# Kernel optimization log

Measured on AMD Instinct MI355X. Metric: run time of the kernel, lower is better.

The kernel has to match this reference:

```python
"""One inference step of a 4-layer chunk-causal hybrid streaming encoder trunk.

Layer i uses token mixer (i mod 2): even layers = multi-head latent attention (MLA,
DeepSeek-V3 style, low-rank q and kv compression plus a decoupled shared rotary key),
odd layers = multi-scale causal pooling mixer (PoolFormer style, windows 2/4/8/16 over
four channel groups). Every layer is followed by a gated ConvFFN (causal depthwise
conv, width 3, between up-projection and SiLU gate). Sandwich RMSNorm around every
sub-layer; the post-norm output is added to the residual.

Inputs:
  x_prompt    (BATCH, SEQ, D_MODEL)            first SEQ frames of BATCH new streams
  x_sample    (DEC_BATCH, DEC_SEQ, D_MODEL)    next frames of DEC_BATCH running streams
  cache_ckv   (N_MLA_LAYERS, DEC_BATCH, PAST_LEN, KV_LORA)   normalised kv latents
  cache_krope (N_MLA_LAYERS, DEC_BATCH, PAST_LEN, D_ROPE)    rotated shared keys
  state_pool  (N_POOL_LAYERS, DEC_BATCH, POOL_HIST, D_MODEL) last 15 normed pooler inputs
  state_conv  (DEPTH, DEC_BATCH, CONV_WIDTH-1, 2*D_FF)       last 2 up-projected FFN rows
  followed by the weights.
Outputs (tuple):
  y_prompt     (BATCH, SEQ, D_MODEL)
  y_sample     (DEC_BATCH, DEC_SEQ, D_MODEL)
  new_ckv_p    (N_MLA_LAYERS, BATCH, SEQ, KV_LORA)
  new_krope_p  (N_MLA_LAYERS, BATCH, SEQ, D_ROPE)
  new_pool_p   (N_POOL_LAYERS, BATCH, POOL_HIST, D_MODEL)
  new_conv_p   (DEPTH, BATCH, CONV_WIDTH-1, 2*D_FF)
  new_ckv_s    (N_MLA_LAYERS, DEC_BATCH, DEC_SEQ, KV_LORA)
  new_krope_s  (N_MLA_LAYERS, DEC_BATCH, DEC_SEQ, D_ROPE)
  new_pool_s   (N_POOL_LAYERS, DEC_BATCH, POOL_HIST, D_MODEL)
  new_conv_s   (DEPTH, DEC_BATCH, CONV_WIDTH-1, 2*D_FF)
"""
import jax, jax.numpy as jnp
from jax import lax

D_MODEL = 2048
BATCH = 8
SEQ = 4096
DEPTH = 4
DEC_BATCH = 32
DEC_SEQ = 16
PAST_LEN = 2048

CHUNK = 64
Q_BLOCK = 128
N_HEADS = 16
Q_LORA = 512
KV_LORA = 512
D_NOPE = 128
D_ROPE = 64
D_V = 128
ROPE_BASE = 10000.0
ATTN_SCALE = (D_NOPE + D_ROPE) ** -0.5
POOL_WINDOWS = (2, 4, 8, 16)
N_POOL_GROUPS = len(POOL_WINDOWS)
POOL_GROUP_DIM = D_MODEL // N_POOL_GROUPS
POOL_HIST = max(POOL_WINDOWS) - 1
D_FF = 5632
CONV_WIDTH = 3
N_MLA_LAYERS = (DEPTH + 1) // 2
N_POOL_LAYERS = DEPTH // 2
EPS = 1e-6


def rms_norm(x, g):
    xf = x.astype(jnp.float32)
    y = xf * lax.rsqrt(jnp.mean(xf * xf, axis=-1, keepdims=True) + EPS)
    return (y * g.astype(jnp.float32)).astype(x.dtype)


def rope(x, pos):
    half = D_ROPE // 2
    inv = ROPE_BASE ** (-jnp.arange(half, dtype=jnp.float32) / half)
    ang = pos[:, None] * inv[None, :]
    shape = (1, pos.shape[0]) + (1,) * (x.ndim - 3) + (half,)
    c = jnp.cos(ang).reshape(shape)
    s = jnp.sin(ang).reshape(shape)
    xf = x.astype(jnp.float32)
    x1, x2 = xf[..., :half], xf[..., half:]
    return jnp.concatenate([x1 * c - x2 * s, x1 * s + x2 * c], axis=-1).astype(x.dtype)


def chunk_mask(qpos, kpos):
    return (kpos // CHUNK)[None, :] <= (qpos // CHUNK)[:, None]


def masked_softmax(s, mask):
    s = s.astype(jnp.float32) * ATTN_SCALE
    s = jnp.where(mask[None, None], s, -jnp.inf)
    return jax.nn.softmax(s, axis=-1)


def mla_project(h, pos, w_dq, q_norm, w_uq, w_dkv, kv_norm):
    B, S, _ = h.shape
    cq = rms_norm(h @ w_dq, q_norm)
    q = (cq @ w_uq).reshape(B, S, N_HEADS, D_NOPE + D_ROPE)
    q_nope = q[..., :D_NOPE]
    q_rope = rope(q[..., D_NOPE:], pos)
    kv = h @ w_dkv
    ckv = rms_norm(kv[..., :KV_LORA], kv_norm)
    kr = rope(kv[..., KV_LORA:], pos)
    return q_nope, q_rope, ckv, kr


def mla_prompt(h, w_dq, q_norm, w_uq, w_dkv, kv_norm, w_uk, w_uv, w_o):
    B, S, _ = h.shape
    pos_i = jnp.arange(S, dtype=jnp.int32)
    q_nope, q_rope, ckv, kr = mla_project(h, pos_i.astype(jnp.float32), w_dq, q_norm, w_uq, w_dkv, kv_norm)
    k_nope = jnp.einsum('bkc,chd->bkhd', ckv, w_uk)
    v = jnp.einsum('bkc,chd->bkhd', ckv, w_uv)
    outs = []
    for j in range(S // Q_BLOCK):
        q0, q1 = j * Q_BLOCK, (j + 1) * Q_BLOCK
        s = (jnp.einsum('bqhd,bkhd->bhqk', q_nope[:, q0:q1], k_nope[:, :q1])
             + jnp.einsum('bqhr,bkr->bhqk', q_rope[:, q0:q1], kr[:, :q1]))
        p = masked_softmax(s, chunk_mask(pos_i[q0:q1], pos_i[:q1])).astype(v.dtype)
        outs.append(jnp.einsum('bhqk,bkhd->bqhd', p, v[:, :q1]))
    o = jnp.concatenate(outs, axis=1).reshape(B, S, N_HEADS * D_V)
    return o @ w_o, ckv, kr


def mla_sample(h, cache_ckv, cache_kr, w_dq, q_norm, w_uq, w_dkv, kv_norm, w_uk, w_uv, w_o):
    B, S, _ = h.shape
    P = cache_ckv.shape[1]
    qpos = P + jnp.arange(S, dtype=jnp.int32)
    kpos = jnp.arange(P + S, dtype=jnp.int32)
    q_nope, q_rope, ckv, kr = mla_project(h, qpos.astype(jnp.float32), w_dq, q_norm, w_uq, w_dkv, kv_norm)
    ckv_all = jnp.concatenate([cache_ckv, ckv], axis=1)
    kr_all = jnp.concatenate([cache_kr, kr], axis=1)
    q_lat = jnp.einsum('bqhd,chd->bqhc', q_nope, w_uk)
    s = (jnp.einsum('bqhc,bkc->bhqk', q_lat, ckv_all)
         + jnp.einsum('bqhr,bkr->bhqk', q_rope, kr_all))
    p = masked_softmax(s, chunk_mask(qpos, kpos)).astype(ckv_all.dtype)
    o_lat = jnp.einsum('bhqk,bkc->bqhc', p, ckv_all)
    o = jnp.einsum('bqhc,chd->bqhd', o_lat, w_uv).reshape(B, S, N_HEADS * D_V)
    return o @ w_o, ckv, kr


def pool_mix(h, hist, pos0, w_pool, scale):
    B, S, D = h.shape
    Hh = hist.shape[1]
    xcat = jnp.concatenate([hist, h], axis=1)
    T = Hh + S
    pos = (pos0 - Hh) + jnp.arange(T, dtype=jnp.float32)
    xg = xcat.astype(jnp.float32).reshape(B, T, N_POOL_GROUPS, POOL_GROUP_DIM)
    cs = jnp.cumsum(xg, axis=1)
    means = []
    for g, w in enumerate(POOL_WINDOWS):
        csg = cs[:, :, g]
        lag = jnp.pad(csg, ((0, 0), (w, 0), (0, 0)))[:, :T]
        cnt = jnp.minimum(jnp.float32(w), pos + 1.0)
        means.append(((csg - lag) / cnt[None, :, None])[:, Hh:])
    mean = jnp.stack(means, axis=2)
    d = (mean - xg[:, Hh:]).astype(h.dtype)
    y = jnp.einsum('bsgc,gcd->bsgd', d, w_pool).reshape(B, S, D) * scale
    return y, xcat[:, T - POOL_HIST:]


def conv_ffn(h, hist, w_up, conv_w, conv_b, w_down):
    S = h.shape[1]
    up = h @ w_up
    upad = jnp.concatenate([hist, up], axis=1)
    c = conv_b
    for k in range(CONV_WIDTH):
        c = c + conv_w[k] * upad[:, k:k + S]
    gate, val = c[..., :D_FF], c[..., D_FF:]
    out = (jax.nn.silu(gate) * val) @ w_down
    return out, upad[:, upad.shape[1] - (CONV_WIDTH - 1):]


def setup_inputs(seed: int = 0) -> dict:
    key = jax.random.key(seed)
    ks = jax.random.split(key, 21)
    f32 = jnp.float32

    def nrm(k, shape, scale=1.0):
        return jax.random.normal(k, shape, f32) * scale

    NM, NP = N_MLA_LAYERS, N_POOL_LAYERS
    return {
        "x_prompt": nrm(ks[0], (BATCH, SEQ, D_MODEL)),
        "x_sample": nrm(ks[1], (DEC_BATCH, DEC_SEQ, D_MODEL)),
        "cache_ckv": nrm(ks[2], (NM, DEC_BATCH, PAST_LEN, KV_LORA)),
        "cache_krope": nrm(ks[3], (NM, DEC_BATCH, PAST_LEN, D_ROPE)),
        "state_pool": nrm(ks[4], (NP, DEC_BATCH, POOL_HIST, D_MODEL)),
        "state_conv": nrm(ks[5], (DEPTH, DEC_BATCH, CONV_WIDTH - 1, 2 * D_FF)),
        "norm_g": 1.0 + nrm(ks[6], (DEPTH, 4, D_MODEL), 0.05),
        "mla_w_dq": nrm(ks[7], (NM, D_MODEL, Q_LORA), D_MODEL ** -0.5),
        "mla_q_norm": 1.0 + nrm(ks[8], (NM, Q_LORA), 0.05),
        "mla_w_uq": nrm(ks[9], (NM, Q_LORA, N_HEADS * (D_NOPE + D_ROPE)), Q_LORA ** -0.5),
        "mla_w_dkv": nrm(ks[10], (NM, D_MODEL, KV_LORA + D_ROPE), D_MODEL ** -0.5),
        "mla_kv_norm": 1.0 + nrm(ks[11], (NM, KV_LORA), 0.05),
        "mla_w_uk": nrm(ks[12], (NM, KV_LORA, N_HEADS, D_NOPE), KV_LORA ** -0.5),
        "mla_w_uv": nrm(ks[13], (NM, KV_LORA, N_HEADS, D_V), KV_LORA ** -0.5),
        "mla_w_o": nrm(ks[14], (NM, N_HEADS * D_V, D_MODEL), (N_HEADS * D_V) ** -0.5),
        "pool_w": nrm(ks[15], (NP, N_POOL_GROUPS, POOL_GROUP_DIM, POOL_GROUP_DIM), POOL_GROUP_DIM ** -0.5),
        "pool_scale": 1.0 + nrm(ks[16], (NP, D_MODEL), 0.1),
        "ffn_w_up": nrm(ks[17], (DEPTH, D_MODEL, 2 * D_FF), D_MODEL ** -0.5),
        "ffn_conv_w": nrm(ks[18], (DEPTH, CONV_WIDTH, 2 * D_FF), CONV_WIDTH ** -0.5),
        "ffn_conv_b": nrm(ks[19], (DEPTH, 2 * D_FF), 0.01),
        "ffn_w_down": nrm(ks[20], (DEPTH, D_FF, D_MODEL), D_FF ** -0.5),
    }


def reference(x_prompt, x_sample, cache_ckv, cache_krope, state_pool, state_conv, norm_g,
              mla_w_dq, mla_q_norm, mla_w_uq, mla_w_dkv, mla_kv_norm, mla_w_uk, mla_w_uv, mla_w_o,
              pool_w, pool_scale, ffn_w_up, ffn_conv_w, ffn_conv_b, ffn_w_down):
    xp, xs = x_prompt, x_sample
    B = xp.shape[0]
    ckv_p, kr_p, ckv_s, kr_s = [], [], [], []
    pool_p, pool_s, conv_p, conv_s = [], [], [], []
    for i in range(DEPTH):
        g = norm_g[i]
        hp = rms_norm(xp, g[0])
        hs = rms_norm(xs, g[0])
        j = i // 2
        if i % 2 == 0:
            w = (mla_w_dq[j], mla_q_norm[j], mla_w_uq[j], mla_w_dkv[j], mla_kv_norm[j],
                 mla_w_uk[j], mla_w_uv[j], mla_w_o[j])
            mp, c_p, r_p = mla_prompt(hp, *w)
            ms, c_s, r_s = mla_sample(hs, cache_ckv[j], cache_krope[j], *w)
            ckv_p.append(c_p); kr_p.append(r_p); ckv_s.append(c_s); kr_s.append(r_s)
        else:
            mp, st_p = pool_mix(hp, hp[:, :0], 0, pool_w[j], pool_scale[j])
            ms, st_s = pool_mix(hs, state_pool[j], PAST_LEN, pool_w[j], pool_scale[j])
            pool_p.append(st_p); pool_s.append(st_s)
        xp = xp + rms_norm(mp, g[1])
        xs = xs + rms_norm(ms, g[1])
        hp = rms_norm(xp, g[2])
        hs = rms_norm(xs, g[2])
        zero_hist = jnp.zeros((B, CONV_WIDTH - 1, 2 * D_FF), hp.dtype)
        fp, cv_p = conv_ffn(hp, zero_hist, ffn_w_up[i], ffn_conv_w[i], ffn_conv_b[i], ffn_w_down[i])
        fs, cv_s = conv_ffn(hs, state_conv[i], ffn_w_up[i], ffn_conv_w[i], ffn_conv_b[i], ffn_w_down[i])
        conv_p.append(cv_p); conv_s.append(cv_s)
        xp = xp + rms_norm(fp, g[3])
        xs = xs + rms_norm(fs, g[3])
    return (xp, xs,
            jnp.stack(ckv_p), jnp.stack(kr_p), jnp.stack(pool_p), jnp.stack(conv_p),
            jnp.stack(ckv_s), jnp.stack(kr_s), jnp.stack(pool_s), jnp.stack(conv_s))
```

## Files before the change

### kernel.hip

```cpp
#define DBL_MASK 0u
#ifndef MK_PER_PHASE
#define MK_PER_PHASE 0
#endif
#include <hip/hip_runtime.h>
#include <cstdio>
#include <cstdint>
namespace pg8 {
#define PG8_LAS __attribute__((address_space(3)))
#define PG8_GAS __attribute__((address_space(1)))
typedef unsigned short bf16_t;
typedef short bf16x8 __attribute__((ext_vector_type(8)));
typedef float f32x4 __attribute__((ext_vector_type(4)));
typedef unsigned u32x4 __attribute__((ext_vector_type(4)));
typedef unsigned u32x2 __attribute__((ext_vector_type(2)));
constexpr int BM = 256, BK = 64, HALF = 128, HTB = HALF * BK * 2  , STAGE_BYTES = 8 * HTB, NXCD = 8, WGM = 8;

__host__ __device__ __forceinline__ int lds_byte(int r, int c) { const int st = (r >> 4) * 2 + (c >> 5), rr = r & 15, cc = c & 31, ob = rr * 64 + cc * 2; return st * 1024 + (ob ^ (((ob >> 9) & 1) << 5)); }
__host__ __device__ __forceinline__ void stage_rc(int b, int& R, int& C) { const int st = b / 1024, sb = b % 1024, swz = sb ^ (((sb >> 9) & 1) << 5); R = (st >> 1) * 16 + swz / 64; C = (st & 1) * 32 + (swz % 64) / 2; }
__host__ __device__ __forceinline__ int perm32(int rho) { const int n = rho >> 4, i = rho & 15; return 8 * (i >> 2) + 4 * n + (i & 3); }

struct Unit { int pm, pn; };

struct OrderBase {
    int nM, nN, nwg, G, c;
// ... 527 lines not shown
__device__ __forceinline__ void xcd_barrier_complete(unsigned* bar, unsigned x, unsigned& nloc, unsigned& nx) {
    const unsigned G = gridDim.x * gridDim.y * gridDim.z;
    unsigned sum, cnt, mine, sp = 0u;
    for (;;) {
        sum = 0u; cnt = 0u; mine = 0u;
#pragma unroll
        for (unsigned j = 0; j < 16; ++j) { const unsigned c = xb_ld(&bar[XB_XCNT(j)]); sum += c; cnt += (c > 0u) ? 1u : 0u; mine = (j == x) ? c : mine; }
        if (sum == G) break;
        __builtin_amdgcn_s_sleep(1);
        if ((++sp & 255u) == 0u) { if (xb_ld(&bar[XB_TMO])) break; if (sp > XB_SPIN_CAP) { atomicAdd(&bar[XB_TMO], 1u); break; } }
    }
    nloc = mine > 0u ? mine : 1u; nx = cnt > 0u ? cnt : 1u;
}
__device__ __forceinline__ void xcd_barrier(const XcdBarrier& b) {
    asm volatile("s_waitcnt vmcnt(0)" ::: "memory");
    __syncthreads();
    if (threadIdx.x == 0) {
        unsigned* bar = b.bar;
        __builtin_amdgcn_s_waitcnt(0);
        unsigned nloc = b.st[0], nx = b.st[1];
        if (nloc == 0u) { xcd_barrier_complete(bar, b.x, nloc, nx); b.st[0] = nloc; b.st[1] = nx; }
        const unsigned old = xb_add(&bar[XB_XSUB(b.x)], 1u);
        const unsigned gen = old / nloc;
        if (old + 1u == (gen + 1u) * nloc) {
            __builtin_amdgcn_fence(__ATOMIC_RELEASE, "agent");
            asm volatile("s_waitcnt vmcnt(0)" ::: "memory");
            const unsigned og = xb_add(&bar[XB_TOP], 1u);
            const unsigned tg = og / nx;
            if (og + 1u == (tg + 1u) * nx) xb_add(&bar[XB_TOPGEN], 1u);
            else XB_SPIN(xb_ld(&bar[XB_TOPGEN]) == tg, bar);
            __builtin_amdgcn_fence(__ATOMIC_ACQUIRE, "agent");
            xb_add(&bar[XB_XGEN(b.x)], 1u);
            asm volatile("s_waitcnt vmcnt(0)" ::: "memory");
        } else {
            XB_SPIN(xb_ld(&bar[XB_XGEN(b.x)]) == gen, bar);
            __builtin_amdgcn_fence(__ATOMIC_ACQUIRE, "agent");
            asm volatile("s_waitcnt vmcnt(0)" ::: "memory");
        }
    }
    __syncthreads();
}

constexpr int RING_OFF = 0, RING_BYTES = 131072;
constexpr int LDSCTL_OFF = RING_BYTES, MISC_OFF = LDSCTL_OFF + 320;
constexpr int LDS_BYTES = 147456;
static_assert(att::SHM_ATTN <= RING_BYTES, "attention scratch fits the ring");

struct Frame {
    LAS unsigned char* lds;
    int tid, lane, wave;
    int vcu, G;
    float* out; unsigned char* ws;
};
constexpr int PTR_OFF = MISC_OFF + 256;
__device__ __forceinline__ const float* inp(const Frame& F, int i) {
    int off = PTR_OFF + 8 * i; asm volatile("" : "+s"(off));
    const unsigned long long v = *(const LAS unsigned long long*)(F.lds + off);
    const unsigned lo = __builtin_amdgcn_readfirstlane((unsigned)v), hi = __builtin_amdgcn_readfirstlane((unsigned)(v >> 32));
    return (const float*)(((unsigned long long)hi << 32) | lo);
}
__device__ __forceinline__ void frame_lanes(Frame& F) {
    int t = threadIdx.x; asm volatile("" : "+v"(t)); F.tid = t; F.lane = t & 63; F.wave = __builtin_amdgcn_readfirstlane(t >> 6);
    unsigned long long w = (unsigned long long)F.ws, o = (unsigned long long)F.out; unsigned l = (unsigned)(unsigned long long)F.lds; int g = F.G, v = F.vcu;
    asm volatile("" : "+s"(w), "+s"(o), "+s"(l), "+s"(g), "+s"(v));
    F.ws = (unsigned char*)w; F.out = (float*)o; F.lds = (LAS unsigned char*)(unsigned long long)l; F.G = g; F.vcu = v;
}
__device__ __forceinline__ float shx(float v, int o, int lane) { return __builtin_bit_cast(float, __builtin_amdgcn_ds_bpermute((lane ^ o) << 2, __builtin_bit_cast(int, v))); }
__device__ __forceinline__ float wave_sum(float v, int lane) {
#pragma unroll
    for (int o = 1; o < 64; o <<= 1) v += shx(v, o, lane);
    return v;
}
__device__ __forceinline__ float wave_max(float v, int lane) {
#pragma unroll
    for (int o = 1; o < 64; o <<= 1) v = fmaxf(v, shx(v, o, lane));
    return v;
}

__device__ __forceinline__ int dest_row(int map, int row_off, int n) {
    if (map == 1) { return n < DFF ? ((n >> 7) * 256 + (n & 127)) : (((n - DFF) >> 7) * 256 + 128 + ((n - DFF) & 127)); }
    if (map == 2) { const int h = n / 192, d = n - h * 192; if (d < 128) return n; const int i = d - 128; return h * 192 + 128 + (i < 32 ? 2 * i : 2 * (i - 32) + 1); }
    return row_off + n;
}
__device__ __forceinline__ void transpose_item(const float* W, int ldw, bf16* WT, int ldt, int map, int row_off, int kb, int nb, LAS float* scr, int lane, const float* ks = nullptr, bf16* RM = nullptr, int ldr = 0) {
    const int k0 = 64 * kb, n0 = 32 * nb;
#pragma unroll
    for (int i = 0; i < 8; ++i) { const int kk = 8 * i + (lane >> 3), c4 = (lane & 7) * 4; f32x4 v = *(const GAS f32x4*)(W + (size_t)(k0 + kk) * ldw + n0 + c4);
        if (ks) v = v * ((const GAS float*)ks)[k0 + kk];
        LAS float* d = scr + kk * 33 + c4; d[0] = v.x; d[1] = v.y; d[2] = v.z; d[3] = v.w; }
    LDS_WAIT(); asm volatile("" ::: "memory");
    const int c = lane & 7;
#pragma unroll
    for (int j = 0; j < 4; ++j) { const int n = (lane >> 3) + 8 * j; const LAS float* s = scr + (8 * c) * 33 + n;
        v4u o; o.x = pk2(s[0 * 33], s[1 * 33]); o.y = pk2(s[2 * 33], s[3 * 33]); o.z = pk2(s[4 * 33], s[5 * 33]); o.w = pk2(s[6 * 33], s[7 * 33]);
        *(GAS v4u*)(WT + (size_t)dest_row(map, row_off, n0 + n) * ldt + k0 + 8 * c) = o; }
    if (RM) {
        const LAS float* s = scr + lane * 33;
#pragma unroll
        for (int q = 0; q < 4; ++q) { v4u o; o.x = pk2(s[8 * q], s[8 * q + 1]); o.y = pk2(s[8 * q + 2], s[8 * q + 3]); o.z = pk2(s[8 * q + 4], s[8 * q + 5]); o.w = pk2(s[8 * q + 6], s[8 * q + 7]);
            *(GAS v4u*)(RM + (size_t)(k0 + lane) * ldr + n0 + 8 * q) = o; }
    }
    LDS_WAIT(); asm volatile("" ::: "memory");
}

__device__ __forceinline__ void p0_prologue(Frame& F) {
    frame_lanes(F);
    LAS float* scr = (LAS float*)(F.lds + RING_OFF + F.wave * 16384);
    const int gw = F.vcu * NWAVES + F.wave, NGW = F.G * NWAVES;
    {
        float* ct = (float*)(F.ws + WS_ROPE); float* st = ct + 4096 * 32;
        for (int idx = (F.vcu * NWAVES + F.wave) * 64 + F.lane; idx < 4096 * 32; idx += NGW * 64) {
            const int pos = idx >> 5, i = idx & 31;
            double inv = 1.0; for (int k = 0; k < i; ++k) inv *= 0.7498942093324558273;
            double a = (double)pos * inv;
            const double twopi = 6.283185307179586476925287; a -= twopi * __builtin_rint(a / twopi);
            const double x = a * 0.125, x2 = x * x;
            double s = x * (1.0 + x2 * (-1.0 / 6 + x2 * (1.0 / 120 + x2 * (-1.0 / 5040 + x2 * (1.0 / 362880 + x2 * (-1.0 / 39916800))))));
            double c = 1.0 + x2 * (-0.5 + x2 * (1.0 / 24 + x2 * (-1.0 / 720 + x2 * (1.0 / 40320 + x2 * (-1.0 / 3628800 + x2 * (1.0 / 479001600))))));
#pragma unroll
            for (int k = 0; k < 3; ++k) { const double s2 = 2.0 * s * c, c2 = 1.0 - 2.0 * s * s; s = s2; c = c2; }
            ((GAS float*)ct)[idx] = (float)c; ((GAS float*)st)[idx] = (float)s;
        }
    }
    constexpr int I_DQ = 32 * 16, I_DKV = 32 * 18, I_UQ = 8 * 96, I_UK = 8 * 64, I_UV = 8 * 64, I_O = 32 * 64, I_MLA = I_DQ + I_DKV + I_UQ + I_UK + I_UV + I_O;
    constexpr int I_POOL = 4 * 8 * 16;
    constexpr int NITEMS = 2 * I_MLA + 2 * I_POOL;
    for (int it = gw; it < NITEMS; it += NGW) {
        const float* W; const float* ks = nullptr; int ldw, ldt, map = 0, row_off = 0, nnb, r; bf16* WT;
        if (it < 2 * I_MLA) {
            const int j = it / I_MLA; r = it - j * I_MLA; unsigned char* wb = F.ws + WS_W + j * W_MLA;
            if (r < I_DQ) { W = inp(F, 7) + (size_t)j * 2048 * 512; ldw = 512; WT = (bf16*)(wb + WO_DQKV); ldt = 2048; nnb = 16; ks = inp(F, 6) + (size_t)(2 * j) * 4 * DM; }
            else if ((r -= I_DQ) < I_DKV) { W = inp(F, 10) + (size_t)j * 2048 * 576; ldw = 576; WT = (bf16*)(wb + WO_DQKV); ldt = 2048; nnb = 18; row_off = 512; ks = inp(F, 6) + (size_t)(2 * j) * 4 * DM; }
            else if ((r -= I_DKV) < I_UQ) { W = inp(F, 9) + (size_t)j * 512 * 3072; ldw = 3072; WT = (bf16*)(wb + WO_UQ); ldt = 512; nnb = 96; map = 2; }
            else if ((r -= I_UQ) < I_UK) { W = inp(F, 12) + (size_t)j * 512 * 2048; ldw = 2048; WT = (bf16*)(wb + WO_UKV); ldt = 512; nnb = 64; }
            else if ((r -= I_UK) < I_UV) { W = inp(F, 13) + (size_t)j * 512 * 2048; ldw = 2048; WT = (bf16*)(wb + WO_UKV); ldt = 512; nnb = 64; row_off = 2048; }
            else { r -= I_UV; W = inp(F, 14) + (size_t)j * 2048 * 2048; ldw = 2048; WT = (bf16*)(wb + WO_O); ldt = 2048; nnb = 64; }
        } else {
            r = it - 2 * I_MLA; const int jg = r / (8 * 16); r -= jg * (8 * 16);
            W = inp(F, 15) + (size_t)jg * 512 * 512; ldw = 512; WT = (bf16*)(F.ws + WS_WPOOL + (size_t)(jg >> 2) * 2 * MiB); ldt = 512; nnb = 16; row_off = (jg & 3) * 512;
        }
        transpose_item(W, ldw, WT, ldt, map, row_off, r / nnb, r % nnb, scr, F.lane, ks);
    }
    for (int row = gw; row < 2 * 8192; row += NGW) {
        const int j = row >> 13, hc = row & 8191, h = hc >> 9, c = hc & 511;
        const GAS float* src = (const GAS float*)(inp(F, 12) + (size_t)j * 512 * 2048 + (size_t)c * 2048 + h * 128 + 2 * F.lane);
        GAS unsigned* dst = (GAS unsigned*)((unsigned*)(F.ws + WS_W + j * W_MLA + WO_UK2) + (size_t)hc * 128);
        dst[F.lane] = pk2(src[0], src[1]); dst[64 + F.lane] = 0u;
    }
}

__device__ __forceinline__ void convert_ffn(Frame& F, int L) {
    LAS float* scr = (LAS float*)(F.lds + RING_OFF + F.wave * 16384);
    const int gw = F.vcu * NWAVES + F.wave, NGW = F.G * NWAVES;
    constexpr int I_UP = 32 * 352, I_DN = 88 * 64;
    const float* wu = inp(F, 17) + (size_t)L * 2048 * NUP; const float* wd = inp(F, 20) + (size_t)L * DFF * 2048; const float* g2 = inp(F, 6) + (size_t)(L * 4 + 2) * DM;
    for (int it = gw; it < I_UP + I_DN; it += NGW) {
        if (it < I_UP) transpose_item(wu, NUP, (bf16*)(F.ws + WS_WFFN + WO_UP), 2048, 1, 0, it / 352, it % 352, scr, F.lane, g2);
        else { const int r = it - I_UP; transpose_item(wd, 2048, (bf16*)(F.ws + WS_WFFN + WO_DOWN), DFF, 0, 0, r / 64, r % 64, scr, F.lane); }
    }
}
__device__ __forceinline__ void norm0_phase(Frame& F) {
    frame_lanes(F);
    const int gw = F.vcu * NWAVES + F.wave, NGW = F.G * NWAVES;
    const float* xp = inp(F, 0); const float* xs = inp(F, 1);
    bf16* XB = (bf16*)(F.ws + WS_XB); float* RS = (float*)(F.ws + WS_RS);
    for (int row = gw; row < T; row += NGW) {
        const float* xin = row < TP ? xp + (size_t)row * DM : xs + (size_t)(row - TP) * DM;
        f32x4 x[8]; float s2 = 0.f;
#pragma unroll
        for (int j = 0; j < 8; ++j) x[j] = *(const GAS f32x4*)(xin + (F.lane + 64 * j) * 4);
#pragma unroll
        for (int j = 0; j < 8; ++j) s2 += (x[j].x * x[j].x + x[j].y * x[j].y) + (x[j].z * x[j].z + x[j].w * x[j].w);
        const float r2 = 1.0f / sqrtf(wave_sum(s2, F.lane) * (1.0f / DM) + EPS);
#pragma unroll
        for (int j = 0; j < 8; ++j) { v2u w; w.x = pk2(x[j].x, x[j].y); w.y = pk2(x[j].z, x[j].w); *(GAS v2u*)(XB + (size_t)row * DM + (F.lane + 64 * j) * 4) = w; }
        if (F.lane == 0) ((GAS float*)RS)[row] = r2;
    }
}
template <bool LAST, bool POOLST>
__device__ __forceinline__ void norm_phase(Frame& F, const bf16* mres, const float* slab, int ns, const float* g_post, const float* g_pre, float* pool_p, float* pool_s, bool poison, bool dry = false) {
    frame_lanes(F);
    const int gw = F.vcu * NWAVES + F.wave, NGW = F.G * NWAVES;
    bf16* XB = (bf16*)(F.ws + WS_XB); bf16* XBo = dry ? (bf16*)(F.ws + WS_BIG) : XB;
    float* RS = (float*)(F.ws + WS_RS);
    f32x4 gp[8];
#pragma unroll
    for (int j = 0; j < 8; ++j) gp[j] = *(const GAS f32x4*)(g_post + (F.lane + 64 * j) * 4);
    for (int row = gw; row < T; row += NGW) {
        f32x4 x[8], mv[8];
#pragma unroll
        for (int j = 0; j < 8; ++j) { const v2u w = *(const GAS v2u*)(XB + (size_t)row * DM + (F.lane + 64 * j) * 4); x[j] = (f32x4){bflo(w.x), bfhi(w.x), bflo(w.y), bfhi(w.y)}; }
        if (ns > 0 && row >= TP) {
#pragma unroll
            for (int j = 0; j < 8; ++j) mv[j] = (f32x4){0.f, 0.f, 0.f, 0.f};
            for (int k = 0; k < ns; ++k) {
#pragma unroll
                for (int j = 0; j < 8; ++j) mv[j] = mv[j] + *(const GAS f32x4*)(slab + ((size_t)k * TS + (row - TP)) * DM + (F.lane + 64 * j) * 4); }
        } else {
#pragma unroll
            for (int j = 0; j < 8; ++j) { const v2u w = *(const GAS v2u*)(mres + (size_t)row * DM + (F.lane + 64 * j) * 4); mv[j] = (f32x4){bflo(w.x), bfhi(w.x), bflo(w.y), bfhi(w.y)}; } }
        float ss = 0.f;
#pragma unroll
        for (int j = 0; j < 8; ++j) ss += (mv[j].x * mv[j].x + mv[j].y * mv[j].y) + (mv[j].z * mv[j].z + mv[j].w * mv[j].w);
        const float r1 = 1.0f / sqrtf(wave_sum(ss, F.lane) * (1.0f / DM) + EPS);
#pragma unroll
        for (int j = 0; j < 8; ++j) x[j] = x[j] + mv[j] * r1 * gp[j];
        if (LAST) {
            if (poison) {
#pragma unroll
                for (int j = 0; j < 8; ++j) x[j] = x[j] * __builtin_nanf("");
            }
#pragma unroll
            for (int j = 0; j < 8; ++j) *(GAS f32x4*)(F.out + (size_t)row * DM + (F.lane + 64 * j) * 4) = x[j];
        } else {
#pragma unroll
            for (int j = 0; j < 8; ++j) { v2u w; w.x = pk2(x[j].x, x[j].y); w.y = pk2(x[j].z, x[j].w); *(GAS v2u*)(XBo + (size_t)row * DM + (F.lane + 64 * j) * 4) = w; }
            float s2 = 0.f;
#pragma unroll
            for (int j = 0; j < 8; ++j) s2 += (x[j].x * x[j].x + x[j].y * x[j].y) + (x[j].z * x[j].z + x[j].w * x[j].w);
            const float r2 = 1.0f / sqrtf(wave_sum(s2, F.lane) * (1.0f / DM) + EPS);
            if (F.lane == 0) ((GAS float*)RS)[row] = r2;
            if (POOLST) {
                float* ps = nullptr;
                if (row < TP) { const int s = row & (SEQ - 1); if (s >= SEQ - 15) ps = pool_p + ((size_t)(row >> 12) * 15 + (s - (SEQ - 15))) * DM; }
                else { const int qi = (row - TP) & 15; if (qi >= 1) ps = pool_s + ((size_t)((row - TP) >> 4) * 15 + (qi - 1)) * DM; }
                if (ps) {
#pragma unroll
                    for (int j = 0; j < 8; ++j) { const int c = (F.lane + 64 * j) * 4; *(GAS f32x4*)(ps + c) = x[j] * r2 * *(const GAS f32x4*)(g_pre + c); } }
            }
        }
    }
}

__device__ __forceinline__ void s1_phase(Frame& F, int j) {
    frame_lanes(F);
    const int gw = F.vcu * NWAVES + F.wave, NGW = F.G * NWAVES, lane = F.lane;
    const float* raw = (const float*)(F.ws + WS_MB);
    const float* qn = inp(F, 8) + j * 512; const float* kn = inp(F, 11) + j * 512;
    const float* ct = (const float*)(F.ws + WS_ROPE); const float* st = ct + 4096 * 32;
    bf16* CQ = (bf16*)(F.ws + WS_CQ); bf16* CKVB = (bf16*)(F.ws + WS_CKVB); bf16* KRB = (bf16*)(F.ws + WS_KRB);
    bf16* KALL = (bf16*)(F.ws + WS_KALL); bf16* VT = (bf16*)(F.ws + WS_VT);
    f32x4 gqn[2], gkn[2];
#pragma unroll
    for (int i = 0; i < 2; ++i) { gqn[i] = *(const GAS f32x4*)(qn + (lane + 64 * i) * 4); gkn[i] = *(const GAS f32x4*)(kn + (lane + 64 * i) * 4); }
    for (int row = gw; row < T; row += NGW) {
        const float* rr = raw + (size_t)row * 1280;
        f32x4 a[2], b[2]; float ssa = 0.f, ssb = 0.f;
#pragma unroll
        for (int i = 0; i < 2; ++i) { a[i] = *(const GAS f32x4*)(rr + (lane + 64 * i) * 4); b[i] = *(const GAS f32x4*)(rr + 512 + (lane + 64 * i) * 4);
            ssa += (a[i].x * a[i].x + a[i].y * a[i].y) + (a[i].z * a[i].z + a[i].w * a[i].w); ssb += (b[i].x * b[i].x + b[i].y * b[i].y) + (b[i].z * b[i].z + b[i].w * b[i].w); }
        const float rs_row = ((const GAS float*)(F.ws + WS_RS))[row];
#pragma unroll
        for (int i = 0; i < 2; ++i) { a[i] = a[i] * rs_row; b[i] = b[i] * rs_row; }
        ssa *= rs_row * rs_row; ssb *= rs_row * rs_row;
        const float kv = ((const GAS float*)rr)[1024 + lane] * rs_row;
        const float ra = 1.0f / sqrtf(wave_sum(ssa, lane) * (1.0f / 512) + EPS), rb = 1.0f / sqrtf(wave_sum(ssb, lane) * (1.0f / 512) + EPS);
        const bool prompt = row < TP;
        const int sb = (row - TP) >> 4, qi = (row - TP) & 15;
        const int pos = prompt ? (row & (SEQ - 1)) : 2048 + qi;
        float* o_ckv = prompt ? F.out + O_CKV_P + ((size_t)j * TP + row) * 512 : F.out + O_CKV_S + ((size_t)j * TS + (row - TP)) * 512;
        float* o_kr = prompt ? F.out + O_KR_P + ((size_t)j * TP + row) * 64 : F.out + O_KR_S + ((size_t)j * TS + (row - TP)) * 64;
#pragma unroll
        for (int i = 0; i < 2; ++i) {
            const int c = (lane + 64 * i) * 4;
            const f32x4 q = a[i] * ra * gqn[i]; v2u w; w.x = pk2(q.x, q.y); w.y = pk2(q.z, q.w); *(GAS v2u*)(CQ + (size_t)row * 512 + c) = w;
            const f32x4 k = b[i] * rb * gkn[i]; *(GAS f32x4*)(o_ckv + c) = k; v2u wk; wk.x = pk2(k.x, k.y); wk.y = pk2(k.z, k.w);
            if (prompt) *(GAS v2u*)(CKVB + (size_t)row * 512 + c) = wk;
            else { *(GAS v2u*)(KALL + ((size_t)sb * 2304 + 2048 + qi) * 640 + c) = wk;
                GAS bf16* vt = (GAS bf16*)(VT + ((size_t)sb * 512 + c) * 2304 + 2048 + qi); vt[0] = (bf16)(wk.x & 0xffff); vt[2304] = (bf16)(wk.x >> 16); vt[2 * 2304] = (bf16)(wk.y & 0xffff); vt[3 * 2304] = (bf16)(wk.y >> 16); }
        }
        const float other = shx(kv, 32, lane); const int i5 = lane & 31; const float cs = ((const GAS float*)ct)[pos * 32 + i5], sn = ((const GAS float*)st)[pos * 32 + i5];
        const float rot = lane < 32 ? kv * cs - other * sn : other * sn + kv * cs;
        ((GAS float*)o_kr)[lane] = rot;
        const float rot_hi = shx(rot, 32, lane);
        if (lane < 32) { const unsigned w = pk2(rot, rot_hi);
            if (prompt) ((GAS unsigned*)(KRB + (size_t)row * 64))[lane] = w; else ((GAS unsigned*)(KALL + ((size_t)sb * 2304 + 2048 + qi) * 640 + 512))[lane] = w; }
        else if (!prompt) ((GAS unsigned*)(KALL + ((size_t)sb * 2304 + 2048 + qi) * 640 + 576))[lane - 32] = 0u;
    }
    const float* cck = inp(F, 2) + (size_t)j * 32 * 2048 * 512; const float* ckr = inp(F, 3) + (size_t)j * 32 * 2048 * 64;
    for (int r = gw; r < 32 * 2304; r += NGW) {
        const int b = r / 2304, key = r - b * 2304; GAS unsigned* dst = (GAS unsigned*)(KALL + (size_t)r * 640);
        if (key < 2048) {
            const float kr = ((const GAS float*)ckr)[((size_t)b * 2048 + key) * 64 + lane]; const float kh = shx(kr, 32, lane);
            if (lane < 32) dst[256 + lane] = pk2(kr, kh); else dst[288 + lane - 32] = 0u;
        } else if (key >= 2064) {
#pragma unroll
            for (int i = 0; i < 5; ++i) dst[lane + 64 * i] = 0u;
        }
    }
    { LAS float* scr = (LAS float*)(F.lds + RING_OFF + F.wave * 16384);
      for (int it = gw; it < 32 * 512; it += NGW) { const int b = it >> 9, r = it & 511;
          transpose_item(cck + (size_t)b * 2048 * 512, 512, VT + (size_t)b * 512 * 2304, 2304, 0, 0, r >> 4, r & 15, scr, lane, nullptr, KALL + (size_t)b * 2304 * 640, 640); }
      for (int r = gw; r < 32 * 512; r += NGW) { GAS unsigned* dst = (GAS unsigned*)(VT + (size_t)r * 2304 + 2064); dst[lane] = 0u; if (lane < 56) dst[64 + lane] = 0u; }
    }
}

__device__ __forceinline__ void qlat_rope_copy(Frame& F) {
    frame_lanes(F);
    const bf16* Q = (const bf16*)(F.ws + WS_Q); bf16* QL = (bf16*)(F.ws + WS_QLAT);
    for (int idx = (F.vcu * NWAVES + F.wave) * 64 + F.lane; idx < 8192 * 16; idx += F.G * NWAVES * 64) {
        const int row = idx >> 4, ch = idx & 15, b = row >> 8, h = (row >> 4) & 15, qi = row & 15;
        v4u v = (v4u){0u, 0u, 0u, 0u};
        if (ch < 8) v = *(const GAS v4u*)(Q + (size_t)(TP + b * 16 + qi) * 3072 + h * 192 + 128 + ch * 8);
        *(GAS v4u*)(QL + (size_t)row * 640 + 512 + ch * 8) = v;
    }
}

__device__ __forceinline__ void softmax_phase(Frame& F) {
    frame_lanes(F);
    const float* S = (const float*)(F.ws + WS_S); bf16* P = (bf16*)(F.ws + WS_P);
    const int gw = F.vcu * NWAVES + F.wave, NGW = F.G * NWAVES, lane = F.lane;
    constexpr float C = att::SCALE * 1.4426950408889634f;
    for (int row = gw; row < 8192; row += NGW) {
        f32x4 v[9]; float mx = -1e30f;
#pragma unroll
        for (int j = 0; j < 9; ++j) { const int c = lane * 4 + 256 * j; v[j] = *(const GAS f32x4*)(S + (size_t)row * 2304 + c);
            if (c >= 2064) v[j] = (f32x4){-1e30f, -1e30f, -1e30f, -1e30f};
            mx = fmaxf(mx, fmaxf(fmaxf(v[j].x, v[j].y), fmaxf(v[j].z, v[j].w))); }
        mx = wave_max(mx, lane); float sum = 0.f;
#pragma unroll
        for (int j = 0; j < 9; ++j) { const int c = lane * 4 + 256 * j;
            v[j].x = __builtin_amdgcn_exp2f((v[j].x - mx) * C); v[j].y = __builtin_amdgcn_exp2f((v[j].y - mx) * C); v[j].z = __builtin_amdgcn_exp2f((v[j].z - mx) * C); v[j].w = __builtin_amdgcn_exp2f((v[j].w - mx) * C);
            if (c >= 2064) v[j] = (f32x4){0.f, 0.f, 0.f, 0.f};
            sum += (v[j].x + v[j].y) + (v[j].z + v[j].w); }
        const float inv = 1.0f / wave_sum(sum, lane);
#pragma unroll
        for (int j = 0; j < 9; ++j) { const int c = lane * 4 + 256 * j; v2u w; w.x = pk2(v[j].x * inv, v[j].y * inv); w.y = pk2(v[j].z * inv, v[j].w * inv); *(GAS v2u*)(P + (size_t)row * 2304 + c) = w; }
    }
}

template <int G> __device__ __forceinline__ void pool_group_prompt(const bf16* X, const GAS float* RS, bf16* Dd, const float* g0, int t0, int s0, int lane) {
    constexpr int W = 2 << G, H = W - 1;
    const int c = G * 512 + lane * 8;
    const bool hv = s0 > 0;
    const int rrow = t0 - 15 + lane; const float rsv = (lane < 31 && rrow >= 0) ? RS[rrow] : 0.f;
    v4u x[H + 16];
#pragma unroll
    for (int r = 0; r < H + 16; ++r) { x[r] = (v4u){0u, 0u, 0u, 0u}; if (r >= H || hv) x[r] = *(const GAS v4u*)(X + (size_t)(t0 - H + r) * DM + c); }
    const f32x4 ga = *(const GAS f32x4*)(g0 + c), gb = *(const GAS f32x4*)(g0 + c + 4);
    float S[8];
#pragma unroll
    for (int e = 0; e < 8; ++e) S[e] = 0.f;
#define PD_ROWF(v, rs, f) do { f[0] = bflo(v.x) * rs; f[1] = bfhi(v.x) * rs; f[2] = bflo(v.y) * rs; f[3] = bfhi(v.y) * rs; f[4] = bflo(v.z) * rs; f[5] = bfhi(v.z) * rs; f[6] = bflo(v.w) * rs; f[7] = bfhi(v.w) * rs; } while (0)
#pragma unroll
    for (int r = 0; r < H; ++r) { const float rs = __builtin_bit_cast(float, __builtin_amdgcn_readlane(__builtin_bit_cast(int, rsv), 15 - H + r)); float f[8]; PD_ROWF(x[r], rs, f);
#pragma unroll
        for (int e = 0; e < 8; ++e) S[e] += f[e]; }
#pragma unroll
    for (int i = 0; i < 16; ++i) {
        const float rs = __builtin_bit_cast(float, __builtin_amdgcn_readlane(__builtin_bit_cast(int, rsv), 15 + i)); float f[8]; PD_ROWF(x[H + i], rs, f);
#pragma unroll
        for (int e = 0; e < 8; ++e) S[e] += f[e];
        const int s = s0 + i; const float ic = 1.0f / (float)((s + 1) < W ? (s + 1) : W);
        v4u o; o.x = pk2((S[0] * ic - f[0]) * ga.x, (S[1] * ic - f[1]) * ga.y); o.y = pk2((S[2] * ic - f[2]) * ga.z, (S[3] * ic - f[3]) * ga.w);
        o.z = pk2((S[4] * ic - f[4]) * gb.x, (S[5] * ic - f[5]) * gb.y); o.w = pk2((S[6] * ic - f[6]) * gb.z, (S[7] * ic - f[7]) * gb.w);
        *(GAS v4u*)(Dd + (size_t)(t0 + i) * DM + c) = o;
        { const float rl = __builtin_bit_cast(float, __builtin_amdgcn_readlane(__builtin_bit_cast(int, rsv), 15 - H + i)); float fl[8]; PD_ROWF(x[i], rl, fl);
#pragma unroll
          for (int e = 0; e < 8; ++e) S[e] -= fl[e]; }
    }
#undef PD_ROWF
}
__device__ __forceinline__ void pool_d_phase(Frame& F, int j, const float* g0) {
    frame_lanes(F);
    const bf16* X = (const bf16*)(F.ws + WS_XB); bf16* Dd = (bf16*)(F.ws + WS_ACT); const GAS float* RS = (const GAS float*)(F.ws + WS_RS);
    const float* hist = inp(F, 4) + (size_t)j * 32 * 15 * DM;
    const int gw = F.vcu * NWAVES + F.wave, NGW = F.G * NWAVES, lane = F.lane;
    for (int ch = gw; ch < TP / 16; ch += NGW) {
        const int t0 = ch * 16, s0 = t0 & (SEQ - 1);
        pool_group_prompt<0>(X, RS, Dd, g0, t0, s0, lane); pool_group_prompt<1>(X, RS, Dd, g0, t0, s0, lane);
        pool_group_prompt<2>(X, RS, Dd, g0, t0, s0, lane); pool_group_prompt<3>(X, RS, Dd, g0, t0, s0, lane);
    }
    for (int row = TP + gw; row < T; row += NGW) {
        const int s = (row - TP) & 15; const int sb = (row - TP) >> 4;
#pragma unroll
// ... 203 lines not shown
```

Measured before the change: 13.20 ms.

## Software-pipeline weight transposes and row-wise phases with prefetched loads

Transpose work items are now processed in pairs, issuing both sets of global loads before the LDS transpose and store, so memory latency overlaps. The norm0, residual and s1 row loops prefetch the next row's inputs into registers while the current row is processed. The krope/zero-fill loop over KALL is rewritten to be thread-indexed instead of wave-per-row. This trades higher register pressure, which may lower occupancy, for more loads in flight.

```diff
diff --git a/kernel.hip b/kernel.hip
--- a/kernel.hip
+++ b/kernel.hip
@@ -633,27 +633,52 @@
     if (map == 2) { const int h = n / 192, d = n - h * 192; if (d < 128) return n; const int i = d - 128; return h * 192 + 128 + (i < 32 ? 2 * i : 2 * (i - 32) + 1); }
     return row_off + n;
 }
-__device__ __forceinline__ void transpose_item(const float* W, int ldw, bf16* WT, int ldt, int map, int row_off, int kb, int nb, LAS float* scr, int lane, const float* ks = nullptr, bf16* RM = nullptr, int ldr = 0) {
-    const int k0 = 64 * kb, n0 = 32 * nb;
-#pragma unroll
-    for (int i = 0; i < 8; ++i) { const int kk = 8 * i + (lane >> 3), c4 = (lane & 7) * 4; f32x4 v = *(const GAS f32x4*)(W + (size_t)(k0 + kk) * ldw + n0 + c4);
-        if (ks) v = v * ((const GAS float*)ks)[k0 + kk];
-        LAS float* d = scr + kk * 33 + c4; d[0] = v.x; d[1] = v.y; d[2] = v.z; d[3] = v.w; }
+struct TrJob { const float* W; int ldw; bf16* WT; int ldt, map, row_off; const float* ks; bf16* RM; int ldr; int k0, n0; };
+__device__ __forceinline__ void tr_load(const TrJob& J, int lane, f32x4 (&v)[8]) {
+#pragma unroll
+    for (int i = 0; i < 8; ++i) { const int kk = 8 * i + (lane >> 3), c4 = (lane & 7) * 4; v[i] = *(const GAS f32x4*)(J.W + (size_t)(J.k0 + kk) * J.ldw + J.n0 + c4);
+        if (J.ks) v[i] = v[i] * ((const GAS float*)J.ks)[J.k0 + kk]; }
+}
+__device__ __forceinline__ void tr_finish(const TrJob& J, const f32x4 (&v)[8], LAS float* scr, int lane) {
+#pragma unroll
+    for (int i = 0; i < 8; ++i) { const int kk = 8 * i + (lane >> 3), c4 = (lane & 7) * 4; LAS float* d = scr + kk * 33 + c4; d[0] = v[i].x; d[1] = v[i].y; d[2] = v[i].z; d[3] = v[i].w; }
     LDS_WAIT(); asm volatile("" ::: "memory");
     const int c = lane & 7;
 #pragma unroll
-    for (int j = 0; j < 4; ++j) { const int n = (lane >> 3) + 8 * j; const LAS float* s = scr + (8 * c) * 33 + n;
-        v4u o; o.x = pk2(s[0 * 33], s[1 * 33]); o.y = pk2(s[2 * 33], s[3 * 33]); o.z = pk2(s[4 * 33], s[5 * 33]); o.w = pk2(s[6 * 33], s[7 * 33]);
-        *(GAS v4u*)(WT + (size_t)dest_row(map, row_off, n0 + n) * ldt + k0 + 8 * c) = o; }
-    if (RM) {
-        const LAS float* s = scr + lane * 33;
-#pragma unroll
-        for (int q = 0; q < 4; ++q) { v4u o; o.x = pk2(s[8 * q], s[8 * q + 1]); o.y = pk2(s[8 * q + 2], s[8 * q + 3]); o.z = pk2(s[8 * q + 4], s[8 * q + 5]); o.w = pk2(s[8 * q + 6], s[8 * q + 7]);
-            *(GAS v4u*)(RM + (size_t)(k0 + lane) * ldr + n0 + 8 * q) = o; }
+    for (int j = 0; j < 4; ++j) { const int n = (lane >> 3) + 8 * j; const LAS float* p = scr + (8 * c) * 33 + n;
+        v4u o; o.x = pk2(p[0 * 33], p[1 * 33]); o.y = pk2(p[2 * 33], p[3 * 33]); o.z = pk2(p[4 * 33], p[5 * 33]); o.w = pk2(p[6 * 33], p[7 * 33]);
+        *(GAS v4u*)(J.WT + (size_t)dest_row(J.map, J.row_off, J.n0 + n) * J.ldt + J.k0 + 8 * c) = o; }
+    if (J.RM) {
+        const LAS float* p = scr + lane * 33;
+#pragma unroll
+        for (int q = 0; q < 4; ++q) { v4u o; o.x = pk2(p[8 * q], p[8 * q + 1]); o.y = pk2(p[8 * q + 2], p[8 * q + 3]); o.z = pk2(p[8 * q + 4], p[8 * q + 5]); o.w = pk2(p[8 * q + 6], p[8 * q + 7]);
+            *(GAS v4u*)(J.RM + (size_t)(J.k0 + lane) * J.ldr + J.n0 + 8 * q) = o; }
     }
     LDS_WAIT(); asm volatile("" ::: "memory");
 }
-
+#define TR_LOOP(NITEMS, JOBEXPR) do { for (int it_ = gw; it_ < (NITEMS); it_ += 2 * NGW) { \
+        f32x4 va_[8], vb_[8]; const int itb_ = it_ + NGW; const bool hb_ = itb_ < (NITEMS); \
+        int it = it_; const TrJob ja_ = (JOBEXPR); it = hb_ ? itb_ : it_; const TrJob jb_ = (JOBEXPR); \
+        tr_load(ja_, lane, va_); if (hb_) tr_load(jb_, lane, vb_); \
+        tr_finish(ja_, va_, scr, lane); if (hb_) tr_finish(jb_, vb_, scr, lane); } } while (0)
+
+constexpr int P0_I_DQ = 32 * 16, P0_I_DKV = 32 * 18, P0_I_UQ = 8 * 96, P0_I_UK = 8 * 64, P0_I_UV = 8 * 64, P0_I_O = 32 * 64, P0_I_MLA = P0_I_DQ + P0_I_DKV + P0_I_UQ + P0_I_UK + P0_I_UV + P0_I_O, P0_I_POOL = 4 * 8 * 16;
+__device__ __forceinline__ TrJob p0_job(Frame& F, int it) {
+    TrJob J; J.ks = nullptr; J.RM = nullptr; J.ldr = 0; J.map = 0; J.row_off = 0; int nnb, r;
+    if (it < 2 * P0_I_MLA) {
+        const int j = it / P0_I_MLA; r = it - j * P0_I_MLA; unsigned char* wb = F.ws + WS_W + j * W_MLA;
+        if (r < P0_I_DQ) { J.W = inp(F, 7) + (size_t)j * 2048 * 512; J.ldw = 512; J.WT = (bf16*)(wb + WO_DQKV); J.ldt = 2048; nnb = 16; J.ks = inp(F, 6) + (size_t)(2 * j) * 4 * DM; }
+        else if ((r -= P0_I_DQ) < P0_I_DKV) { J.W = inp(F, 10) + (size_t)j * 2048 * 576; J.ldw = 576; J.WT = (bf16*)(wb + WO_DQKV); J.ldt = 2048; nnb = 18; J.row_off = 512; J.ks = inp(F, 6) + (size_t)(2 * j) * 4 * DM; }
+        else if ((r -= P0_I_DKV) < P0_I_UQ) { J.W = inp(F, 9) + (size_t)j * 512 * 3072; J.ldw = 3072; J.WT = (bf16*)(wb + WO_UQ); J.ldt = 512; nnb = 96; J.map = 2; }
+        else if ((r -= P0_I_UQ) < P0_I_UK) { J.W = inp(F, 12) + (size_t)j * 512 * 2048; J.ldw = 2048; J.WT = (bf16*)(wb + WO_UKV); J.ldt = 512; nnb = 64; }
+        else if ((r -= P0_I_UK) < P0_I_UV) { J.W = inp(F, 13) + (size_t)j * 512 * 2048; J.ldw = 2048; J.WT = (bf16*)(wb + WO_UKV); J.ldt = 512; nnb = 64; J.row_off = 2048; }
+        else { r -= P0_I_UV; J.W = inp(F, 14) + (size_t)j * 2048 * 2048; J.ldw = 2048; J.WT = (bf16*)(wb + WO_O); J.ldt = 2048; nnb = 64; }
+    } else {
+        r = it - 2 * P0_I_MLA; const int jg = r / (8 * 16); r -= jg * (8 * 16);
+        J.W = inp(F, 15) + (size_t)jg * 512 * 512; J.ldw = 512; J.WT = (bf16*)(F.ws + WS_WPOOL + (size_t)(jg >> 2) * 2 * MiB); J.ldt = 512; nnb = 16; J.row_off = (jg & 3) * 512;
+    }
+    J.k0 = 64 * (r / nnb); J.n0 = 32 * (r % nnb); return J;
+}
 __device__ __forceinline__ void p0_prologue(Frame& F) {
     frame_lanes(F);
     LAS float* scr = (LAS float*)(F.lds + RING_OFF + F.wave * 16384);
@@ -673,25 +698,8 @@
             ((GAS float*)ct)[idx] = (float)c; ((GAS float*)st)[idx] = (float)s;
         }
     }
-    constexpr int I_DQ = 32 * 16, I_DKV = 32 * 18, I_UQ = 8 * 96, I_UK = 8 * 64, I_UV = 8 * 64, I_O = 32 * 64, I_MLA = I_DQ + I_DKV + I_UQ + I_UK + I_UV + I_O;
-    constexpr int I_POOL = 4 * 8 * 16;
-    constexpr int NITEMS = 2 * I_MLA + 2 * I_POOL;
-    for (int it = gw; it < NITEMS; it += NGW) {
-        const float* W; const float* ks = nullptr; int ldw, ldt, map = 0, row_off = 0, nnb, r; bf16* WT;
-        if (it < 2 * I_MLA) {
-            const int j = it / I_MLA; r = it - j * I_MLA; unsigned char* wb = F.ws + WS_W + j * W_MLA;
-            if (r < I_DQ) { W = inp(F, 7) + (size_t)j * 2048 * 512; ldw = 512; WT = (bf16*)(wb + WO_DQKV); ldt = 2048; nnb = 16; ks = inp(F, 6) + (size_t)(2 * j) * 4 * DM; }
-            else if ((r -= I_DQ) < I_DKV) { W = inp(F, 10) + (size_t)j * 2048 * 576; ldw = 576; WT = (bf16*)(wb + WO_DQKV); ldt = 2048; nnb = 18; row_off = 512; ks = inp(F, 6) + (size_t)(2 * j) * 4 * DM; }
-            else if ((r -= I_DKV) < I_UQ) { W = inp(F, 9) + (size_t)j * 512 * 3072; ldw = 3072; WT = (bf16*)(wb + WO_UQ); ldt = 512; nnb = 96; map = 2; }
-            else if ((r -= I_UQ) < I_UK) { W = inp(F, 12) + (size_t)j * 512 * 2048; ldw = 2048; WT = (bf16*)(wb + WO_UKV); ldt = 512; nnb = 64; }
-            else if ((r -= I_UK) < I_UV) { W = inp(F, 13) + (size_t)j * 512 * 2048; ldw = 2048; WT = (bf16*)(wb + WO_UKV); ldt = 512; nnb = 64; row_off = 2048; }
-            else { r -= I_UV; W = inp(F, 14) + (size_t)j * 2048 * 2048; ldw = 2048; WT = (bf16*)(wb + WO_O); ldt = 2048; nnb = 64; }
-        } else {
-            r = it - 2 * I_MLA; const int jg = r / (8 * 16); r -= jg * (8 * 16);
-            W = inp(F, 15) + (size_t)jg * 512 * 512; ldw = 512; WT = (bf16*)(F.ws + WS_WPOOL + (size_t)(jg >> 2) * 2 * MiB); ldt = 512; nnb = 16; row_off = (jg & 3) * 512;
-        }
-        transpose_item(W, ldw, WT, ldt, map, row_off, r / nnb, r % nnb, scr, F.lane, ks);
-    }
+    constexpr int NITEMS = 2 * P0_I_MLA + 2 * P0_I_POOL;
+    { const int lane = F.lane; TR_LOOP(NITEMS, p0_job(F, it)); }
     for (int row = gw; row < 2 * 8192; row += NGW) {
         const int j = row >> 13, hc = row & 8191, h = hc >> 9, c = hc & 511;
         const GAS float* src = (const GAS float*)(inp(F, 12) + (size_t)j * 512 * 2048 + (size_t)c * 2048 + h * 128 + 2 * F.lane);
@@ -700,26 +708,39 @@
     }
 }
 
+__device__ __forceinline__ TrJob ffn_job(Frame& F, int it, const float* wu, const float* wd, const float* g2) {
+    constexpr int I_UP = 32 * 352; TrJob J; J.RM = nullptr; J.ldr = 0; J.row_off = 0;
+    if (it < I_UP) { J.W = wu; J.ldw = NUP; J.WT = (bf16*)(F.ws + WS_WFFN + WO_UP); J.ldt = 2048; J.map = 1; J.ks = g2; J.k0 = 64 * (it / 352); J.n0 = 32 * (it % 352); }
+    else { const int r = it - I_UP; J.W = wd; J.ldw = 2048; J.WT = (bf16*)(F.ws + WS_WFFN + WO_DOWN); J.ldt = DFF; J.map = 0; J.ks = nullptr; J.k0 = 64 * (r / 64); J.n0 = 32 * (r % 64); }
+    return J;
+}
 __device__ __forceinline__ void convert_ffn(Frame& F, int L) {
     LAS float* scr = (LAS float*)(F.lds + RING_OFF + F.wave * 16384);
     const int gw = F.vcu * NWAVES + F.wave, NGW = F.G * NWAVES;
     constexpr int I_UP = 32 * 352, I_DN = 88 * 64;
     const float* wu = inp(F, 17) + (size_t)L * 2048 * NUP; const float* wd = inp(F, 20) + (size_t)L * DFF * 2048; const float* g2 = inp(F, 6) + (size_t)(L * 4 + 2) * DM;
-    for (int it = gw; it < I_UP + I_DN; it += NGW) {
-        if (it < I_UP) transpose_item(wu, NUP, (bf16*)(F.ws + WS_WFFN + WO_UP), 2048, 1, 0, it / 352, it % 352, scr, F.lane, g2);
-        else { const int r = it - I_UP; transpose_item(wd, 2048, (bf16*)(F.ws + WS_WFFN + WO_DOWN), DFF, 0, 0, r / 64, r % 64, scr, F.lane); }
-    }
+    const int lane = F.lane;
+    TR_LOOP(I_UP + I_DN, ffn_job(F, it, wu, wd, g2));
 }
 __device__ __forceinline__ void norm0_phase(Frame& F) {
     frame_lanes(F);
     const int gw = F.vcu * NWAVES + F.wave, NGW = F.G * NWAVES;
     const float* xp = inp(F, 0); const float* xs = inp(F, 1);
     bf16* XB = (bf16*)(F.ws + WS_XB); float* RS = (float*)(F.ws + WS_RS);
+    f32x4 nx[8];
+#pragma unroll
+    for (int j = 0; j < 8; ++j) nx[j] = (f32x4){0.f, 0.f, 0.f, 0.f};
+    if (gw < T) { const float* xin = gw < TP ? xp + (size_t)gw * DM : xs + (size_t)(gw - TP) * DM;
+#pragma unroll
+        for (int j = 0; j < 8; ++j) nx[j] = *(const GAS f32x4*)(xin + (F.lane + 64 * j) * 4); }
     for (int row = gw; row < T; row += NGW) {
-        const float* xin = row < TP ? xp + (size_t)row * DM : xs + (size_t)(row - TP) * DM;
         f32x4 x[8]; float s2 = 0.f;
 #pragma unroll
-        for (int j = 0; j < 8; ++j) x[j] = *(const GAS f32x4*)(xin + (F.lane + 64 * j) * 4);
+        for (int j = 0; j < 8; ++j) x[j] = nx[j];
+        { const int nrow = row + NGW;
+          if (nrow < T) { const float* xin = nrow < TP ? xp + (size_t)nrow * DM : xs + (size_t)(nrow - TP) * DM;
+#pragma unroll
+              for (int j = 0; j < 8; ++j) nx[j] = *(const GAS f32x4*)(xin + (F.lane + 64 * j) * 4); } }
 #pragma unroll
         for (int j = 0; j < 8; ++j) s2 += (x[j].x * x[j].x + x[j].y * x[j].y) + (x[j].z * x[j].z + x[j].w * x[j].w);
         const float r2 = 1.0f / sqrtf(wave_sum(s2, F.lane) * (1.0f / DM) + EPS);
@@ -737,10 +758,20 @@
     f32x4 gp[8];
 #pragma unroll
     for (int j = 0; j < 8; ++j) gp[j] = *(const GAS f32x4*)(g_post + (F.lane + 64 * j) * 4);
+    v2u nx[8], nm[8];
+#pragma unroll
+    for (int j = 0; j < 8; ++j) { nx[j] = (v2u){0u, 0u}; nm[j] = (v2u){0u, 0u}; }
+    if (gw < T) {
+#pragma unroll
+        for (int j = 0; j < 8; ++j) { nx[j] = *(const GAS v2u*)(XB + (size_t)gw * DM + (F.lane + 64 * j) * 4); nm[j] = *(const GAS v2u*)(mres + (size_t)gw * DM + (F.lane + 64 * j) * 4); } }
     for (int row = gw; row < T; row += NGW) {
-        f32x4 x[8], mv[8];
-#pragma unroll
-        for (int j = 0; j < 8; ++j) { const v2u w = *(const GAS v2u*)(XB + (size_t)row * DM + (F.lane + 64 * j) * 4); x[j] = (f32x4){bflo(w.x), bfhi(w.x), bflo(w.y), bfhi(w.y)}; }
+        f32x4 x[8], mv[8]; v2u cm[8];
+#pragma unroll
+        for (int j = 0; j < 8; ++j) { x[j] = (f32x4){bflo(nx[j].x), bfhi(nx[j].x), bflo(nx[j].y), bfhi(nx[j].y)}; cm[j] = nm[j]; }
+        { const int nrow = row + NGW;
+          if (nrow < T) {
+#pragma unroll
+              for (int j = 0; j < 8; ++j) { nx[j] = *(const GAS v2u*)(XB + (size_t)nrow * DM + (F.lane + 64 * j) * 4); nm[j] = *(const GAS v2u*)(mres + (size_t)nrow * DM + (F.lane + 64 * j) * 4); } } }
         if (ns > 0 && row >= TP) {
 #pragma unroll
             for (int j = 0; j < 8; ++j) mv[j] = (f32x4){0.f, 0.f, 0.f, 0.f};
@@ -749,7 +780,7 @@
                 for (int j = 0; j < 8; ++j) mv[j] = mv[j] + *(const GAS f32x4*)(slab + ((size_t)k * TS + (row - TP)) * DM + (F.lane + 64 * j) * 4); }
         } else {
 #pragma unroll
-            for (int j = 0; j < 8; ++j) { const v2u w = *(const GAS v2u*)(mres + (size_t)row * DM + (F.lane + 64 * j) * 4); mv[j] = (f32x4){bflo(w.x), bfhi(w.x), bflo(w.y), bfhi(w.y)}; } }
+            for (int j = 0; j < 8; ++j) mv[j] = (f32x4){bflo(cm[j].x), bfhi(cm[j].x), bflo(cm[j].y), bfhi(cm[j].y)}; }
         float ss = 0.f;
 #pragma unroll
         for (int j = 0; j < 8; ++j) ss += (mv[j].x * mv[j].x + mv[j].y * mv[j].y) + (mv[j].z * mv[j].z + mv[j].w * mv[j].w);
@@ -783,6 +814,10 @@
     }
 }
 
+__device__ __forceinline__ TrJob vt_job(const float* cck, bf16* VT, bf16* KALL, int it) {
+    const int b = it >> 9, r = it & 511; TrJob J; J.W = cck + (size_t)b * 2048 * 512; J.ldw = 512; J.WT = VT + (size_t)b * 512 * 2304; J.ldt = 2304; J.map = 0; J.row_off = 0; J.ks = nullptr;
+    J.RM = KALL + (size_t)b * 2304 * 640; J.ldr = 640; J.k0 = 64 * (r >> 4); J.n0 = 32 * (r & 15); return J;
+}
 __device__ __forceinline__ void s1_phase(Frame& F, int j) {
     frame_lanes(F);
     const int gw = F.vcu * NWAVES + F.wave, NGW = F.G * NWAVES, lane = F.lane;
@@ -794,17 +829,25 @@
     f32x4 gqn[2], gkn[2];
 #pragma unroll
     for (int i = 0; i < 2; ++i) { gqn[i] = *(const GAS f32x4*)(qn + (lane + 64 * i) * 4); gkn[i] = *(const GAS f32x4*)(kn + (lane + 64 * i) * 4); }
+    f32x4 na[2], nb[2]; float nkv = 0.f, nrs = 0.f;
+#pragma unroll
+    for (int i = 0; i < 2; ++i) { na[i] = (f32x4){0.f, 0.f, 0.f, 0.f}; nb[i] = na[i]; }
+    if (gw < T) { const float* rr = raw + (size_t)gw * 1280;
+#pragma unroll
+        for (int i = 0; i < 2; ++i) { na[i] = *(const GAS f32x4*)(rr + (lane + 64 * i) * 4); nb[i] = *(const GAS f32x4*)(rr + 512 + (lane + 64 * i) * 4); }
+        nkv = ((const GAS float*)rr)[1024 + lane]; nrs = ((const GAS float*)(F.ws + WS_RS))[gw]; }
     for (int row = gw; row < T; row += NGW) {
-        const float* rr = raw + (size_t)row * 1280;
         f32x4 a[2], b[2]; float ssa = 0.f, ssb = 0.f;
-#pragma unroll
-        for (int i = 0; i < 2; ++i) { a[i] = *(const GAS f32x4*)(rr + (lane + 64 * i) * 4); b[i] = *(const GAS f32x4*)(rr + 512 + (lane + 64 * i) * 4);
+        const float rs_row = nrs;
+#pragma unroll
+        for (int i = 0; i < 2; ++i) { a[i] = na[i] * rs_row; b[i] = nb[i] * rs_row;
             ssa += (a[i].x * a[i].x + a[i].y * a[i].y) + (a[i].z * a[i].z + a[i].w * a[i].w); ssb += (b[i].x * b[i].x + b[i].y * b[i].y) + (b[i].z * b[i].z + b[i].w * b[i].w); }
-        const float rs_row = ((const GAS float*)(F.ws + WS_RS))[row];
-#pragma unroll
-        for (int i = 0; i < 2; ++i) { a[i] = a[i] * rs_row; b[i] = b[i] * rs_row; }
-        ssa *= rs_row * rs_row; ssb *= rs_row * rs_row;
-        const float kv = ((const GAS float*)rr)[1024 + lane] * rs_row;
+        const float kv = nkv * rs_row;
+        { const int nrow = row + NGW;
+          if (nrow < T) { const float* rn = raw + (size_t)nrow * 1280;
+#pragma unroll
+              for (int i = 0; i < 2; ++i) { na[i] = *(const GAS f32x4*)(rn + (lane + 64 * i) * 4); nb[i] = *(const GAS f32x4*)(rn + 512 + (lane + 64 * i) * 4); }
+              nkv = ((const GAS float*)rn)[1024 + lane]; nrs = ((const GAS float*)(F.ws + WS_RS))[nrow]; } }
         const float ra = 1.0f / sqrtf(wave_sum(ssa, lane) * (1.0f / 512) + EPS), rb = 1.0f / sqrtf(wave_sum(ssb, lane) * (1.0f / 512) + EPS);
         const bool prompt = row < TP;
         const int sb = (row - TP) >> 4, qi = (row - TP) & 15;
@@ -829,19 +872,18 @@
         else if (!prompt) ((GAS unsigned*)(KALL + ((size_t)sb * 2304 + 2048 + qi) * 640 + 576))[lane - 32] = 0u;
     }
     const float* cck = inp(F, 2) + (size_t)j * 32 * 2048 * 512; const float* ckr = inp(F, 3) + (size_t)j * 32 * 2048 * 64;
-    for (int r = gw; r < 32 * 2304; r += NGW) {
-        const int b = r / 2304, key = r - b * 2304; GAS unsigned* dst = (GAS unsigned*)(KALL + (size_t)r * 640);
-        if (key < 2048) {
-            const float kr = ((const GAS float*)ckr)[((size_t)b * 2048 + key) * 64 + lane]; const float kh = shx(kr, 32, lane);
-            if (lane < 32) dst[256 + lane] = pk2(kr, kh); else dst[288 + lane - 32] = 0u;
-        } else if (key >= 2064) {
-#pragma unroll
-            for (int i = 0; i < 5; ++i) dst[lane + 64 * i] = 0u;
-        }
+    { const int tg = (F.vcu * NWAVES + F.wave) * 64 + lane, NT_ = F.G * NWAVES * 64;
+#pragma unroll 4
+      for (int idx = tg; idx < 32 * 2048 * 32; idx += NT_) {
+          const int rowc = idx >> 5, i = idx & 31, b = rowc >> 11, key = rowc & 2047;
+          const GAS float* src = (const GAS float*)ckr + (size_t)rowc * 64;
+          GAS unsigned* dst = (GAS unsigned*)(KALL + ((size_t)b * 2304 + key) * 640);
+          dst[256 + i] = pk2(src[i], src[i + 32]); dst[288 + i] = 0u; }
+      for (int idx = tg; idx < 32 * 240 * 320; idx += NT_) { const int rz = idx / 320, w = idx - rz * 320, b = rz / 240, key = 2064 + (rz - b * 240);
+          ((GAS unsigned*)(KALL + ((size_t)b * 2304 + key) * 640))[w] = 0u; }
     }
     { LAS float* scr = (LAS float*)(F.lds + RING_OFF + F.wave * 16384);
-      for (int it = gw; it < 32 * 512; it += NGW) { const int b = it >> 9, r = it & 511;
-          transpose_item(cck + (size_t)b * 2048 * 512, 512, VT + (size_t)b * 512 * 2304, 2304, 0, 0, r >> 4, r & 15, scr, lane, nullptr, KALL + (size_t)b * 2304 * 640, 640); }
+      TR_LOOP(32 * 512, vt_job(cck, VT, KALL, it));
       for (int r = gw; r < 32 * 512; r += NGW) { GAS unsigned* dst = (GAS unsigned*)(VT + (size_t)r * 2304 + 2064); dst[lane] = 0u; if (lane < 56) dst[64 + lane] = 0u; }
     }
 }
```

Result: no change. 13.16 ms (-0.3%).
